# Optimization experiments

Hardware: AMD Instinct MI355X
Metric: run time of the kernel (lower is better)

Reference implementation:

```python
import jax, jax.numpy as jnp
from jax import lax
import numpy as np

D_MODEL = 2048
BATCH = 4
SEQ = 4096
DEPTH = 4

GRID_W = 64
CTX_LEN = 256
EPS = 1e-6
N_MOD = 6

MLA_HEADS = 8
MLA_NOPE = 128
MLA_ROPE = 64
MLA_V = 128
MLA_QK = MLA_NOPE + MLA_ROPE
Q_LORA = 512
KV_LORA = 256
MLA_WIDTH = MLA_HEADS * MLA_V
ATTN_BLOCK = 128
ROPE_THETA = 10000.0
ROPE_HALF = MLA_ROPE // 2
ROPE_AXIS = MLA_ROPE // 2

GLA_HEADS = 4
GLA_HEAD_K = 128
GLA_HEAD_V = 256
GLA_KEY = GLA_HEADS * GLA_HEAD_K
GLA_WIDTH = GLA_HEADS * GLA_HEAD_V
GK_RANK = 16
GK_NORMALIZER = 16.0
GLA_CHUNK = 64

MIX_WIDTH = MLA_WIDTH + GLA_WIDTH
IN_SPLITS = (Q_LORA, KV_LORA, MLA_ROPE, GLA_KEY, GLA_KEY, GLA_WIDTH, GLA_WIDTH, GK_RANK, GK_RANK)
IN_COLS = sum(IN_SPLITS)

PEER_HEADS = 8
PEER_DKEY = 256
N_KEYS = 128
N_EXPERTS = N_KEYS * N_KEYS
PEER_TOPK = 16
PEER_BLOCK = 128


def rmsnorm(x, g):
    xf = x.astype(jnp.float32)
    y = xf * lax.rsqrt(jnp.mean(xf * xf, axis=-1, keepdims=True) + EPS)
    return (y * g.astype(jnp.float32)).astype(x.dtype)


def modulate(x, g, shift, scale):
    return rmsnorm(x, g) * (1 + scale) + shift


def axial_rope_tables(t, dtype):
    rows = t // GRID_W
    row = jnp.repeat(jnp.arange(rows, dtype=jnp.float32), GRID_W)
    col = jnp.tile(jnp.arange(GRID_W, dtype=jnp.float32), rows)
    inv_freq = 1.0 / (ROPE_THETA ** (jnp.arange(0, ROPE_AXIS, 2, dtype=jnp.float32) / ROPE_AXIS))
    ang = jnp.concatenate([row[:, None] * inv_freq, col[:, None] * inv_freq], axis=-1)
    return jnp.cos(ang).astype(dtype), jnp.sin(ang).astype(dtype)


def apply_rope(x, cos, sin):
    x1, x2 = x[..., :ROPE_HALF], x[..., ROPE_HALF:]
    cos = cos[None, :, None, :]
    sin = sin[None, :, None, :]
    return jnp.concatenate([x1 * cos - x2 * sin, x1 * sin + x2 * cos], axis=-1)


def mixer_projections(h, w_in, q_norm_g, kv_norm_g, w_uq, w_ukv, w_gk2, b_gk, rope):
    b, t, _ = h.shape
    splits = [int(i) for i in np.cumsum(IN_SPLITS[:-1])]
    c_q, c_kv, k_r, gq, gk, gv, gg, lr_f, lr_b = jnp.split(h @ w_in, splits, axis=-1)
    q = (rmsnorm(c_q, q_norm_g) @ w_uq).reshape(b, t, MLA_HEADS, MLA_QK)
    kv = (rmsnorm(c_kv, kv_norm_g) @ w_ukv).reshape(b, t, MLA_HEADS, MLA_NOPE + MLA_V)
    q_nope, q_rope = q[..., :MLA_NOPE], q[..., MLA_NOPE:]
    k_nope, v = kv[..., :MLA_NOPE], kv[..., MLA_NOPE:]
    k_rope = k_r[:, :, None, :]
    if rope is not None:
        cos, sin = rope
        q_rope = apply_rope(q_rope, cos, sin)
        k_rope = apply_rope(k_rope, cos, sin)
    q = jnp.concatenate([q_nope, q_rope], axis=-1)
    k = jnp.concatenate([k_nope, jnp.broadcast_to(k_rope, (b, t, MLA_HEADS, MLA_ROPE))], axis=-1)

    def heads(z, d):
        return z.reshape(b, t, GLA_HEADS, d).transpose(0, 2, 1, 3)

    def log_decay(lr, i):
        z = (lr @ w_gk2[i] + b_gk[i]).astype(jnp.float32)
        return heads(jax.nn.log_sigmoid(z) / GK_NORMALIZER, GLA_HEAD_K)

    gla = (heads(gq, GLA_HEAD_K) * (GLA_HEAD_K ** -0.5), heads(gk, GLA_HEAD_K), heads(gv, GLA_HEAD_V),
           log_decay(lr_f, 0), log_decay(lr_b, 1), gg)
    return (q, k, v), gla


def attend(q, k, v):
    s = jnp.einsum('bqhd,bkhd->bhqk', q, k).astype(jnp.float32) * (MLA_QK ** -0.5)
    p = jax.nn.softmax(s, axis=-1).astype(v.dtype)
    return jnp.einsum('bhqk,bkhd->bqhd', p, v)


def latent_attention(q, k_all, v_all):
    b, t, h, d = q.shape
    nb = t // ATTN_BLOCK
    qb = q.reshape(b, nb, ATTN_BLOCK, h, d).transpose(1, 0, 2, 3, 4)
    ob = lax.map(lambda blk: attend(blk, k_all, v_all), qb)
    return ob.transpose(1, 0, 2, 3, 4).reshape(b, t, h * MLA_V)


def gla_chunked(q, k, v, loga, s0):
    b, h, t, dk = q.shape
    dv = v.shape[-1]
    n = t // GLA_CHUNK
    f32 = jnp.float32
    qc = q.reshape(b, h, n, GLA_CHUNK, dk).astype(f32)
    kc = k.reshape(b, h, n, GLA_CHUNK, dk).astype(f32)
    vc = v.reshape(b, h, n, GLA_CHUNK, dv).astype(f32)
    cum = jnp.cumsum(loga.reshape(b, h, n, GLA_CHUNK, dk).astype(f32), axis=3)
    last = cum[..., -1:, :]
    q_dec = qc * jnp.exp(cum)
    k_dec = kc * jnp.exp(-cum)
    k_end = kc * jnp.exp(last - cum)
    mask = jnp.tril(jnp.ones((GLA_CHUNK, GLA_CHUNK), dtype=bool))
    a = jnp.where(mask, jnp.einsum('bhncd,bhnjd->bhncj', q_dec, k_dec), 0.0)
    o_intra = jnp.einsum('bhncj,bhnje->bhnce', a, vc)
    ds = jnp.einsum('bhncd,bhnce->bhnde', k_end, vc)
    decay = jnp.exp(last[..., 0, :])

    def step(s, inp):
        dec_n, ds_n = inp
        return dec_n[..., None] * s + ds_n, s

    s_final, s_enter = lax.scan(step, s0.astype(f32), (jnp.moveaxis(decay, 2, 0), jnp.moveaxis(ds, 2, 0)))
    s_enter = jnp.moveaxis(s_enter, 0, 2)
    o = o_intra + jnp.einsum('bhncd,bhnde->bhnce', q_dec, s_enter)
    return o.reshape(b, h, t, dv), s_final


def gla_bidirectional(q, k, v, loga_f, loga_b, s0_f, s0_b):
    o_f, s_f = gla_chunked(q, k, v, loga_f, s0_f)
    flip = lambda z: jnp.flip(z, axis=2)
    o_b, s_b = gla_chunked(flip(q), flip(k), flip(v), flip(loga_b), s0_b)
    return o_f + flip(o_b), s_f, s_b


def gla_output(o, gg, norm_g):
    b, h, t, dv = o.shape
    o = rmsnorm(o.transpose(0, 2, 1, 3), norm_g).reshape(b, t, GLA_WIDTH)
    return (o * jax.nn.silu(gg)).astype(gg.dtype)


def token_mixer(h_lat, h_ctx, rope, w_in, q_norm_g, kv_norm_g, w_uq, w_ukv, w_gk2, b_gk,
                gla_norm_g, w_out, ctx_out):
    b, t, _ = h_lat.shape
    (q_l, k_l, v_l), gla_l = mixer_projections(h_lat, w_in, q_norm_g, kv_norm_g, w_uq, w_ukv, w_gk2, b_gk, rope)
    (q_c, k_c, v_c), gla_c = mixer_projections(h_ctx, w_in, q_norm_g, kv_norm_g, w_uq, w_ukv, w_gk2, b_gk, None)
    k_all = jnp.concatenate([k_c, k_l], axis=1)
    v_all = jnp.concatenate([v_c, v_l], axis=1)
    mla_l = latent_attention(q_l, k_all, v_all)
    zeros = jnp.zeros((b, GLA_HEADS, GLA_HEAD_K, GLA_HEAD_V), jnp.float32)
    o_c, s_f, s_b = gla_bidirectional(*gla_c[:5], zeros, zeros)
    o_l, _, _ = gla_bidirectional(*gla_l[:5], s_f, s_b)
    y_lat = jnp.concatenate([mla_l, gla_output(o_l, gla_l[5], gla_norm_g)], axis=-1) @ w_out
    if not ctx_out:
        return y_lat, None
    mla_c = attend(q_c, k_c, v_c).reshape(b, h_ctx.shape[1], MLA_WIDTH)
    y_ctx = jnp.concatenate([mla_c, gla_output(o_c, gla_c[5], gla_norm_g)], axis=-1) @ w_out
    return y_lat, y_ctx


def peer_block(h, w_query, sub_keys, expert_u, expert_v):
    m = h.shape[0]
    q = (h @ w_query).reshape(m, PEER_HEADS, 2, PEER_DKEY // 2)
    s1 = jnp.einsum('mhd,hkd->mhk', q[:, :, 0], sub_keys[0]).astype(jnp.float32)
    s2 = jnp.einsum('mhd,hkd->mhk', q[:, :, 1], sub_keys[1]).astype(jnp.float32)
    s1t, i1 = lax.top_k(s1, PEER_TOPK)
    s2t, i2 = lax.top_k(s2, PEER_TOPK)
    cand = (s1t[..., :, None] + s2t[..., None, :]).reshape(m, PEER_HEADS, PEER_TOPK * PEER_TOPK)
    cand_idx = (i1[..., :, None] * N_KEYS + i2[..., None, :]).reshape(m, PEER_HEADS, PEER_TOPK * PEER_TOPK)
    top_s, pos = lax.top_k(cand, PEER_TOPK)
    idx = jnp.take_along_axis(cand_idx, pos, axis=-1)
    gate = jax.nn.softmax(top_s, axis=-1).astype(h.dtype)
    act = jax.nn.gelu(jnp.einsum('mhkd,md->mhk', expert_u[idx], h)) * gate
    return jnp.einsum('mhk,mhkd->md', act, expert_v[idx])


def peer(h, w_query, sub_keys, expert_u, expert_v):
    b, t, d = h.shape
    hb = h.reshape(-1, PEER_BLOCK, d)
    out = lax.map(lambda blk: peer_block(blk, w_query, sub_keys, expert_u, expert_v), hb)
    return out.reshape(b, t, d)


def setup_inputs(seed: int = 0) -> dict:
    key = jax.random.key(seed)
    ks = jax.random.split(key, 22)
    f32 = jnp.float32
    nrm = lambda k, shape, s: jax.random.normal(k, shape, f32) * s
    gain = lambda k, shape: 1.0 + 0.02 * jax.random.normal(k, shape, f32)
    L, D = DEPTH, D_MODEL
    return {
        'x': nrm(ks[0], (BATCH, SEQ, D), 1.0),
        'c': nrm(ks[1], (BATCH, D), 1.0),
        'ctx': nrm(ks[2], (BATCH, CTX_LEN, D), 1.0),
        'c_ctx': nrm(ks[3], (D,), 1.0),
        'w_ada': nrm(ks[4], (L, D, N_MOD * D), 0.5 * D ** -0.5),
        'b_ada': nrm(ks[5], (L, N_MOD * D), 0.02),
        'norm_mix_g': gain(ks[6], (L, D)),
        'norm_ffn_g': gain(ks[7], (L, D)),
        'w_in': nrm(ks[8], (L, D, IN_COLS), D ** -0.5),
        'q_norm_g': gain(ks[9], (L, Q_LORA)),
        'kv_norm_g': gain(ks[10], (L, KV_LORA)),
        'w_uq': nrm(ks[11], (L, Q_LORA, MLA_HEADS * MLA_QK), Q_LORA ** -0.5),
        'w_ukv': nrm(ks[12], (L, KV_LORA, MLA_HEADS * (MLA_NOPE + MLA_V)), KV_LORA ** -0.5),
        'w_gk2': nrm(ks[13], (L, 2, GK_RANK, GLA_KEY), GK_RANK ** -0.5),
        'b_gk': nrm(ks[14], (L, 2, GLA_KEY), 0.1),
        'gla_norm_g': gain(ks[15], (L, GLA_HEAD_V)),
        'w_out': nrm(ks[16], (L, MIX_WIDTH, D), MIX_WIDTH ** -0.5),
        'w_query': nrm(ks[17], (L, D, PEER_HEADS * PEER_DKEY), D ** -0.5),
        'sub_keys': nrm(ks[18], (L, 2, PEER_HEADS, N_KEYS, PEER_DKEY // 2), (PEER_DKEY // 2) ** -0.5),
        'expert_u': nrm(ks[19], (L, N_EXPERTS, D), D ** -0.5),
        'expert_v': nrm(ks[20], (L, N_EXPERTS, D), D ** -0.5),
# ... rest of the reference not shown
```

## Files before the change

### kernel.hip

```cpp
#include <hip/hip_runtime.h>
#include <cstdio>
#include <cstdint>

#ifndef MK_MULTI
#define MK_MULTI 0
#endif

#define GAS __attribute__((address_space(1)))
#define LAS __attribute__((address_space(3)))
typedef unsigned short bf16_t;
typedef short bf16x8 __attribute__((ext_vector_type(8)));
typedef short s16x4 __attribute__((ext_vector_type(4)));
typedef float f32x2 __attribute__((ext_vector_type(2)));
typedef float f32x4 __attribute__((ext_vector_type(4)));
typedef float f32x16 __attribute__((ext_vector_type(16)));
typedef unsigned u32x2 __attribute__((ext_vector_type(2)));
typedef unsigned u32x4 __attribute__((ext_vector_type(4)));
typedef __bf16 bf16v2 __attribute__((ext_vector_type(2)));
typedef unsigned u32x6 __attribute__((ext_vector_type(6)));
typedef float f32x32 __attribute__((ext_vector_type(32)));
typedef __bf16 bf16x32v __attribute__((ext_vector_type(32)));
typedef unsigned u32x16 __attribute__((ext_vector_type(16)));

constexpr int DM = 2048, NB = 4, SEQ = 4096, CTX = 256, RPB = SEQ + CTX, NTOK = NB * RPB, DEPTH = 4;
// ... 1067 lines not shown
#pragma unroll
        for (int d = k >> 1; d > 0; d >>= 1)
#pragma unroll
            for (int i = 0; i < N; ++i) { const int p = i ^ d; if (p > i) { const bool desc = ((i & k) == 0) || (k == N); const unsigned lo = a[i] < a[p] ? a[i] : a[p], hi = a[i] < a[p] ? a[p] : a[i]; a[i] = desc ? hi : lo; a[p] = desc ? lo : hi; } }
}
__device__ __forceinline__ void tk_scores(unsigned char* ws, LAS float* S, int l, int u, int half, int kb0, int nkb, int lane) {
    const int tile = u >> 3, h = u & 7, r0 = tile * 64, r32 = lane & 31, hi = lane >> 5;
    const bf16_t* qp = (const bf16_t*)(ws + WS_QP) + (size_t)(r0 + r32) * DM + h * 256 + half * 128 + 8 * hi;
    bf16x8 q0[8], q1[8];
#pragma unroll
    for (int ks = 0; ks < 8; ++ks) { q0[ks] = *(const bf16x8*)(qp + ks * 16); q1[ks] = *(const bf16x8*)(qp + (size_t)32 * DM + ks * 16); }
    for (int kb = kb0; kb < kb0 + nkb; ++kb) {
        const bf16_t* kp = (const bf16_t*)(ws + WS_SUBK) + ((size_t)((l * 2 + half) * 8 + h) * 128 + kb * 32 + r32) * 128 + 8 * hi;
        f32x16 a0, a1;
#pragma unroll
        for (int r = 0; r < 16; ++r) { a0[r] = 0.f; a1[r] = 0.f; }
#pragma unroll
        for (int ks = 0; ks < 8; ++ks) { const bf16x8 kk = *(const bf16x8*)(kp + ks * 16);
            a0 = __builtin_amdgcn_mfma_f32_32x32x16_bf16(q0[ks], kk, a0, 0, 0, 0); a1 = __builtin_amdgcn_mfma_f32_32x32x16_bf16(q1[ks], kk, a1, 0, 0, 0); }
#pragma unroll
        for (int r = 0; r < 16; ++r) { S[crow(r, hi) * TK_SSTR + half * 128 + kb * 32 + r32] = a0[r]; S[(32 + crow(r, hi)) * TK_SSTR + half * 128 + kb * 32 + r32] = a1[r]; }
    }
}
__device__ __forceinline__ void peer_topk_phase(const Ptrs& A, LAS unsigned char* L, int l, int wave, int bid, int G) { asm volatile("" : "+s"(wave));
    unsigned char* ws = A.ws(); LAUNDER_G(ws);
    const int NU = (NTOK / 64) * 8;
    LAS float* TV = (LAS float*)(L + TK_TV); LAS int* TI = (LAS int*)(L + TK_TI); LAS int* TAB = (LAS int*)(L + TK_TAB);
    { const int lane = lane_id(); const int tid = wave * 64 + lane;
      if (bid < NU) tk_scores(ws, (LAS float*)(L + TK_S), l, bid, wave >> 2, wave & 3, 1, lane);
      if (tid < 50) { int row = 0;
#pragma unroll
          for (int i = 1; i < 16; ++i) row = tid >= TK_COFF[i] ? i : row;
          int base = 0;
#pragma unroll
          for (int i = 1; i < 16; ++i) base = row == i ? TK_COFF[i] : base;
          TAB[tid] = row * 16 + (tid - base); } }
    __syncthreads();
    int n = 0;
    for (int u = bid; u < NU; u += G, ++n) {
        const int lane = lane_id(); const int tid = wave * 64 + lane;
        const int tile = u >> 3, h = u & 7, r0 = tile * 64;
        LAS float* S = (LAS float*)(L + TK_S + (n & 1) * TK_SBYTES);
    {
        const int item = tid >> 2, q = tid & 3, tok = item & 63, half = item >> 6;
        unsigned k0[16], k1[16];
#pragma unroll
        for (int j = 0; j < 4; ++j) { const f32x4 x = *(const LAS f32x4*)(S + tok * TK_SSTR + half * 128 + q * 32 + j * 4), y = *(const LAS f32x4*)(S + tok * TK_SSTR + half * 128 + q * 32 + 16 + j * 4);
            const int ib = 127 - (q * 32 + 4 * j);
            k0[4 * j] = (f2mono(x.x) & ~127u) | (unsigned)ib; k0[4 * j + 1] = (f2mono(x.y) & ~127u) | (unsigned)(ib - 1); k0[4 * j + 2] = (f2mono(x.z) & ~127u) | (unsigned)(ib - 2); k0[4 * j + 3] = (f2mono(x.w) & ~127u) | (unsigned)(ib - 3);
            k1[4 * j] = (f2mono(y.x) & ~127u) | (unsigned)(ib - 16); k1[4 * j + 1] = (f2mono(y.y) & ~127u) | (unsigned)(ib - 17); k1[4 * j + 2] = (f2mono(y.z) & ~127u) | (unsigned)(ib - 18); k1[4 * j + 3] = (f2mono(y.w) & ~127u) | (unsigned)(ib - 19); }
        bitonic_sort_desc<16>(k0); bitonic_sort_desc<16>(k1);
#pragma unroll
        for (int i = 0; i < 16; ++i) k0[i] = k0[i] > k1[15 - i] ? k0[i] : k1[15 - i];
        bitonic_merge_desc<16>(k0);
#pragma unroll
        for (int o = 1; o < 4; o <<= 1) {
#pragma unroll
            for (int i = 0; i < 16; ++i) k1[i] = (unsigned)shx_i((int)k0[i], o);
#pragma unroll
            for (int i = 0; i < 16; ++i) k0[i] = k0[i] > k1[15 - i] ? k0[i] : k1[15 - i];
            bitonic_merge_desc<16>(k0); }
#pragma unroll
        for (int i = 0; i < 16; ++i) if ((i >> 2) == q) { const int idx = 127 - (int)(k0[i] & 127u); TI[(tok * 2 + half) * 16 + i] = idx; TV[(tok * 2 + half) * 16 + i] = S[tok * TK_SSTR + half * 128 + idx]; }
    }
    __syncthreads();
        if (wave >= 4) { if (u + G < NU) tk_scores(ws, (LAS float*)(L + TK_S + ((n + 1) & 1) * TK_SBYTES), l, u + G, (wave - 4) >> 1, ((wave - 4) & 1) * 2, 2, lane); }
        else
    {
        const int tok = tid >> 2, q = tid & 3;
        unsigned ck[13];
#pragma unroll
        for (int sl = 0; sl < 13; ++sl) { const int n = 4 * sl + q; unsigned key = 0u;
            if (n < 50) { const int code = TAB[n]; const float sum = TV[(tok * 2) * 16 + (code >> 4)] + TV[(tok * 2 + 1) * 16 + (code & 15)]; key = (f2mono(sum) & ~63u) | (unsigned)(63 - n); }
            ck[sl] = key; }
        unsigned win[4] = {0u, 0u, 0u, 0u};
#pragma unroll
        for (int pass = 0; pass < 16; ++pass) {
            unsigned best = ck[0];
#pragma unroll
            for (int sl = 1; sl < 13; ++sl) best = ck[sl] > best ? ck[sl] : best;
#pragma unroll
            for (int o = 1; o < 4; o <<= 1) { const unsigned ob = (unsigned)shx_i((int)best, o); best = ob > best ? ob : best; }
#pragma unroll
            for (int sl = 0; sl < 13; ++sl) ck[sl] = ck[sl] == best ? 0u : ck[sl];
            if ((pass >> 2) == q) win[pass & 3] = best;
        }
        float sm[4]; int ex_idx[4];
#pragma unroll
        for (int w = 0; w < 4; ++w) { const int n = 63 - (int)(win[w] & 63u); const int code = TAB[n]; const int i = code >> 4, j = code & 15;
            sm[w] = TV[(tok * 2) * 16 + i] + TV[(tok * 2 + 1) * 16 + j]; ex_idx[w] = TI[(tok * 2) * 16 + i] * 128 + TI[(tok * 2 + 1) * 16 + j]; }
        const float mx = DPP_F(sm[0], 0x00);
        float ex[4], den = 0.f;
#pragma unroll
        for (int w = 0; w < 4; ++w) { ex[w] = __expf(sm[w] - mx); den += ex[w]; }
        den += shx_f(den, 1); den += shx_f(den, 2);
        const float inv = 1.0f / den;
        int* IDX = (int*)(ws + WS_IDX) + (size_t)(r0 + tok) * 128 + h * 16 + 4 * q; float* GATE = (float*)(ws + WS_GATE) + (size_t)(r0 + tok) * 128 + h * 16 + 4 * q;
        *(u32x4*)IDX = (u32x4){(unsigned)ex_idx[0], (unsigned)ex_idx[1], (unsigned)ex_idx[2], (unsigned)ex_idx[3]};
        *(f32x4*)GATE = (f32x4){ex[0] * inv, ex[1] * inv, ex[2] * inv, ex[3] * inv};
    }
    __syncthreads();
    }
}

__device__ __forceinline__ float gelu_tanh(float x) { const float y = 0.7978845608028654f * (x + 0.044715f * x * x * x); const float t = 1.f - 2.f * __builtin_amdgcn_rcpf(__expf(2.f * y) + 1.f); return 0.5f * x * (1.f + t); }
#ifndef PEER_NEB
#define PEER_NEB 4
#endif
#ifndef PEER_NEC
#define PEER_NEC 4
#endif
template <int NTK>
__device__ __forceinline__ void peer_tokens(const Ptrs& A, unsigned char* ws, const int (&rows)[NTK], int l, int lane) {
    constexpr int NE = PEER_NEB / NTK, NEC = PEER_NEC / NTK;
    const unsigned char* EU = ws + WS_EU + (size_t)l * NEXP * EROW; const unsigned char* EV = ws + WS_EV + (size_t)l * NEXP * EROW;
    const float* SU = (const float*)(ws + WS_SU) + (size_t)l * NEXP; const float* SV = (const float*)(ws + WS_SV) + (size_t)l * NEXP;
    const float* MOD = (const float*)(ws + WS_MOD);
    int hq[NTK][8]; float hoff[NTK]; float out[NTK][32]; unsigned k_lo[NTK], k_hi[NTK]; float g_lo[NTK], g_hi[NTK], s_lo[NTK], s_hi[NTK];
    { const int lane = lane_id();
#pragma unroll
    for (int t = 0; t < NTK; ++t) { const int r = rows[t];
        const bf16_t* hrow = (const bf16_t*)(ws + WS_H) + (size_t)r * DM;
        u32x2 hb[8]; float am = 0.f;
#pragma unroll
        for (int i = 0; i < 8; ++i) { hb[i] = *(const u32x2*)(hrow + (lane + 64 * i) * 4);
            am = fmaxf(am, fmaxf(fmaxf(fabsf(bflo(hb[i].x)), fabsf(bfhi(hb[i].x))), fmaxf(fabsf(bflo(hb[i].y)), fabsf(bfhi(hb[i].y))))); }
        am = wave_max(am);
        const float hs = am > 0.f ? am * (1.0f / 127.0f) : 1.0f, hinv = 1.0f / hs; int hsum = 0;
#pragma unroll
        for (int i = 0; i < 8; ++i) { const int q0 = (int)rintf(bflo(hb[i].x) * hinv), q1 = (int)rintf(bfhi(hb[i].x) * hinv), q2 = (int)rintf(bflo(hb[i].y) * hinv), q3 = (int)rintf(bfhi(hb[i].y) * hinv);
            hsum += (q0 + q1) + (q2 + q3);
            hq[t][i] = (int)(((unsigned)q0 & 255u) | (((unsigned)q1 & 255u) << 8) | (((unsigned)q2 & 255u) << 16) | ((unsigned)q3 << 24)); }
        hsum = wave_sum_i(hsum);
        hoff[t] = 7.5f * (float)hsum;
        const int* ip = (const int*)(ws + WS_IDX) + (size_t)r * 128; const float* gp = (const float*)(ws + WS_GATE) + (size_t)r * 128;
        const int i_lo = ip[lane], i_hi = ip[64 + lane]; g_lo[t] = gp[lane] * SV[i_lo]; g_hi[t] = gp[64 + lane] * SV[i_hi]; s_lo[t] = SU[i_lo] * hs; s_hi[t] = SU[i_hi] * hs;
        unsigned kl = ((unsigned)i_lo << 7) | (unsigned)lane, kh = ((unsigned)i_hi << 7) | (unsigned)(64 + lane);
#pragma unroll
        for (int k = 2; k <= 128; k <<= 1)
#pragma unroll
            for (int d = k >> 1; d > 0; d >>= 1) {
                if (d == 64) { const unsigned a = kl < kh ? kl : kh, c = kl < kh ? kh : kl; kl = a; kh = c; }
                else { const unsigned o0 = (unsigned)shx_i((int)kl, d), o1 = (unsigned)shx_i((int)kh, d);
                    const bool up0 = k == 128 ? true : (k == 64 ? true : ((lane & k) == 0)), up1 = k == 128 ? true : (k == 64 ? false : ((lane & k) == 0));
                    const bool lowhalf = (lane & d) == 0;
                    const unsigned mn0 = kl < o0 ? kl : o0, mx0 = kl < o0 ? o0 : kl, mn1 = kh < o1 ? kh : o1, mx1 = kh < o1 ? o1 : kh;
                    kl = (lowhalf == up0) ? mn0 : mx0; kh = (lowhalf == up1) ? mn1 : mx1; } }
        k_lo[t] = kl; k_hi[t] = kh;
#pragma unroll
        for (int jj = 0; jj < 32; ++jj) out[t][jj] = 0.f;
    }
    }
    const unsigned l16 = (unsigned)lane_id() * 16u;
    for (int k0 = 0; k0 < 128; k0 += NE) {
        float gt[NTK][NE], su[NTK][NE]; u32x4 ua[NTK][NE], va[NTK][NE];
#pragma unroll
        for (int t = 0; t < NTK; ++t)
#pragma unroll
            for (int k = 0; k < NE; ++k) { const int kk = k0 + k;
                const unsigned key = (unsigned)__builtin_amdgcn_readlane((int)(kk < 64 ? k_lo[t] : k_hi[t]), kk & 63); const int ps = (int)(key & 127u), e = (int)(key >> 7);
                gt[t][k] = __builtin_bit_cast(float, __builtin_amdgcn_readlane(__builtin_bit_cast(int, ps < 64 ? g_lo[t] : g_hi[t]), ps & 63));
                ua[t][k] = *(const u32x4*)((EU + (size_t)e * EROW) + l16); va[t][k] = *(const u32x4*)((EV + (size_t)e * EROW) + l16);
                su[t][k] = __builtin_bit_cast(float, __builtin_amdgcn_readlane(__builtin_bit_cast(int, ps < 64 ? s_lo[t] : s_hi[t]), ps & 63)); }
#pragma unroll
        for (int sub = 0; sub < NE; sub += NEC) {
        int si[NTK][NEC];
#pragma unroll
        for (int t = 0; t < NTK; ++t)
#pragma unroll
            for (int k = 0; k < NEC; ++k) { const u32x4 pa = ua[t][sub + k]; const unsigned pw[4] = {pa.x, pa.y, pa.z, pa.w};
                int a0 = 0, a1 = 0;
#pragma unroll
                for (int w = 0; w < 4; ++w) { a0 = __builtin_amdgcn_sdot4((int)(pw[w] & 0x0F0F0F0Fu), hq[t][2 * w], a0, false); a1 = __builtin_amdgcn_sdot4((int)((pw[w] >> 4) & 0x0F0F0F0Fu), hq[t][2 * w + 1], a1, false); }
                si[t][k] = a0 + a1; }
#define PEER_DPP_STEP(ctrl) _Pragma("unroll") for (int t = 0; t < NTK; ++t) _Pragma("unroll") for (int k = 0; k < NEC; ++k) si[t][k] += __builtin_amdgcn_update_dpp(0, si[t][k], ctrl, 0xF, 0xF, true);
        PEER_DPP_STEP(0xB1) PEER_DPP_STEP(0x4E) PEER_DPP_STEP(0x141) PEER_DPP_STEP(0x140)
#undef PEER_DPP_STEP
#pragma unroll
        for (int t = 0; t < NTK; ++t)
#pragma unroll
            for (int k = 0; k < NEC; ++k) si[t][k] = (__builtin_amdgcn_readlane(si[t][k], 0) + __builtin_amdgcn_readlane(si[t][k], 16)) + (__builtin_amdgcn_readlane(si[t][k], 32) + __builtin_amdgcn_readlane(si[t][k], 48));
#pragma unroll
        for (int t = 0; t < NTK; ++t)
#pragma unroll
            for (int k = 0; k < NEC; ++k) { const float s = ((float)si[t][k] - hoff[t]) * su[t][sub + k];
                const float act = gelu_tanh(s) * gt[t][sub + k];
                const u32x4 pa = va[t][sub + k]; const unsigned pw[4] = {pa.x, pa.y, pa.z, pa.w};
#pragma unroll
                for (int w = 0; w < 4; ++w) {
                    const f32x2 f0 = __builtin_amdgcn_cvt_scalef32_pk_f32_fp4(pw[w], 1.0f, 0), f1 = __builtin_amdgcn_cvt_scalef32_pk_f32_fp4(pw[w], 1.0f, 1), f2 = __builtin_amdgcn_cvt_scalef32_pk_f32_fp4(pw[w], 1.0f, 2), f3 = __builtin_amdgcn_cvt_scalef32_pk_f32_fp4(pw[w], 1.0f, 3);
                    out[t][8 * w + 0] = fmaf(act, f0.x, out[t][8 * w + 0]); out[t][8 * w + 1] = fmaf(act, f0.y, out[t][8 * w + 1]); out[t][8 * w + 2] = fmaf(act, f1.x, out[t][8 * w + 2]); out[t][8 * w + 3] = fmaf(act, f1.y, out[t][8 * w + 3]);
                    out[t][8 * w + 4] = fmaf(act, f2.x, out[t][8 * w + 4]); out[t][8 * w + 5] = fmaf(act, f2.y, out[t][8 * w + 5]); out[t][8 * w + 6] = fmaf(act, f3.x, out[t][8 * w + 6]); out[t][8 * w + 7] = fmaf(act, f3.y, out[t][8 * w + 7]); } }
        __builtin_amdgcn_sched_barrier(0);
        }
    }
    const int lane_e = lane_id();
#pragma unroll
    for (int t = 0; t < NTK; ++t) { const int r = rows[t]; const int b = r / RPB, j = r - b * RPB; const bool isctx = j < CTX;
        float* xrow = (float*)(ws + WS_XRES) + (size_t)r * DM; const int mr = isctx ? 4 : b;
        const float* gf = MOD + ((size_t)l * 5 + mr) * NMOD + 5 * DM;
        float ss = 0.f;
#pragma unroll
        for (int i = 0; i < 8; ++i) { const int col = (lane_e + 64 * i) * 4; const f32x4 g4 = *(const f32x4*)(gf + col); f32x4 x4 = *(const f32x4*)(xrow + col);
            x4.x += g4.x * out[t][4 * i]; x4.y += g4.y * out[t][4 * i + 1]; x4.z += g4.z * out[t][4 * i + 2]; x4.w += g4.w * out[t][4 * i + 3];
            out[t][4 * i] = x4.x; out[t][4 * i + 1] = x4.y; out[t][4 * i + 2] = x4.z; out[t][4 * i + 3] = x4.w;
            ss += (x4.x * x4.x + x4.y * x4.y) + (x4.z * x4.z + x4.w * x4.w); }
        ss = wave_sum(ss); const float rstd = 1.0f / sqrtf(ss * (1.0f / DM) + EPS);
        if (l < DEPTH - 1) {
            const float* mp = MOD + ((size_t)(l + 1) * 5 + mr) * NMOD; const float* gn = A.in(6) + (l + 1) * DM; bf16_t* hw = (bf16_t*)(ws + WS_H) + (size_t)r * DM;
#pragma unroll
            for (int i = 0; i < 8; ++i) { const int col = (lane_e + 64 * i) * 4;
                *(f32x4*)(xrow + col) = (f32x4){out[t][4 * i], out[t][4 * i + 1], out[t][4 * i + 2], out[t][4 * i + 3]};
                const f32x4 g4 = *(const f32x4*)(gn + col), sh = *(const f32x4*)(mp + col), sc = *(const f32x4*)(mp + DM + col);
                *(u32x2*)(hw + col) = (u32x2){cvt_pk((out[t][4 * i] * rstd * g4.x) * (1.f + sc.x) + sh.x, (out[t][4 * i + 1] * rstd * g4.y) * (1.f + sc.y) + sh.y),
                                              cvt_pk((out[t][4 * i + 2] * rstd * g4.z) * (1.f + sc.z) + sh.z, (out[t][4 * i + 3] * rstd * g4.w) * (1.f + sc.w) + sh.w)}; }
        } else {
            float* orow = A.out() + ((size_t)b * SEQ + (j - CTX)) * DM; const float* fg = A.in(21);
#pragma unroll
            for (int i = 0; i < 8; ++i) { const int col = (lane_e + 64 * i) * 4; const f32x4 g4 = *(const f32x4*)(fg + col);
                *(f32x4*)(orow + col) = (f32x4){out[t][4 * i] * rstd * g4.x, out[t][4 * i + 1] * rstd * g4.y, out[t][4 * i + 2] * rstd * g4.z, out[t][4 * i + 3] * rstd * g4.w}; }
        }
    }
}
#ifndef PEER_NTK
#define PEER_NTK 2
#endif
__device__ __forceinline__ void peer_rows(const Ptrs& A, LAS unsigned char* L, unsigned xcc, int l, int wave, int bid, int G) { asm volatile("" : "+s"(wave));
    unsigned char* ws = A.ws(); LAUNDER_G(ws); const int gw = bid + G * wave, NGW = G * NWAVES;
    for (int r = gw; r < NTOK; ) {
        const int lane = lane_id();
        int rr[3] = {-1, -1, -1}; int n = 0;
#pragma unroll
        for (int t = 0; t < PEER_NTK; ++t) { while (r < NTOK && rr[t] < 0) { if (!(l == DEPTH - 1 && (r % RPB) < CTX)) { rr[t] = r; ++n; } r += NGW; } }
        if (n == 0) break;
        if (PEER_NTK >= 3 && n == 3) { const int rows[3] = {rr[0], rr[1], rr[2]}; peer_tokens<3>(A, ws, rows, l, lane); }
        else if (PEER_NTK >= 2 && n >= 2) { const int rows[2] = {rr[0], rr[1]}; peer_tokens<2>(A, ws, rows, l, lane); }
        else { const int rows[1] = {rr[0]}; peer_tokens<1>(A, ws, rows, l, lane); }
    }
}

__device__ __forceinline__ void norm2_rows(const Ptrs& A, int l, int wave, int bid, int G) { asm volatile("" : "+s"(wave)); const int lane = lane_id();
    unsigned char* ws = A.ws(); LAUNDER_G(ws); const int gw = bid + G * wave, NGW = G * NWAVES; const float* MOD = (const float*)(ws + WS_MOD);
    for (int r = gw; r < NTOK; r += NGW) {
        float v[4][8]; row_load_f32((const float*)(ws + WS_XRES) + (size_t)r * DM, lane, v);
        const float rstd = row_rstd(v); const float* mp = MOD + ((size_t)l * 5 + modrow(r)) * NMOD;
        norm_mod_store(v, rstd, A.in(7) + l * DM, mp + 3 * DM, mp + 4 * DM, (bf16_t*)(ws + WS_H) + (size_t)r * DM, lane);
    }
}

constexpr int PH_P0A = 0, PH_P0B = 1, PH_L0 = 2, NPL = 9, N_PHASES = PH_L0 + DEPTH * NPL;
__global__ void __launch_bounds__(NTHR, 2) mk_fwd(Args args) {
    extern __shared__ __attribute__((aligned(16))) unsigned char lds_raw[];
    LAS unsigned char* L = (LAS unsigned char*)lds_raw;
    const int wave = __builtin_amdgcn_readfirstlane(threadIdx.x >> 6), bid = blockIdx.x, G = gridDim.x;
    if (wave == 0) { const int ln = lane_id(); if (ln < 16) ((LAS unsigned*)(L + LDS_CTL_OFF))[ln] = 0u;
        if (ln == 0) { LAS unsigned long long* pt = (LAS unsigned long long*)(L + LDS_CTL_OFF + 64);
#pragma unroll
            for (int i = 0; i < 22; ++i) pt[i] = (unsigned long long)(uintptr_t)args.in[i];
            pt[22] = (unsigned long long)(uintptr_t)args.out; pt[23] = (unsigned long long)(uintptr_t)args.ws; } }
    __syncthreads();
    const Ptrs PT{L};
    unsigned* ctl = (unsigned*)(PT.ws() + WS_CTL);
    XcdBarrier bar; bar.bar = ctl + CW_BAR; bar.x = 0; bar.st = nullptr; bar.wv = (unsigned)wave;
#if !MK_MULTI
    bar = xcd_barrier_post(ctl + CW_BAR, (volatile LAS unsigned*)(L + LDS_CTL_OFF) + 8);
    bar.wv = (unsigned)wave;
#endif
    const int lo = args.ph_lo, hi = args.ph_hi;
#ifndef PH_MASK
#define PH_MASK 0x7ff
#endif
#define PHSEL(n) (((PH_MASK) >> (n)) & 1)
#define IN(k) (lo <= (k) && (k) < hi)
#if MK_MULTI
#define SEAM(k) do { } while (0)
#else
#define SEAM(k) do { if (IN(k) && IN((k) + 1)) xcd_barrier(bar); } while (0)
#endif
    if (PHSEL(0) && IN(PH_P0A)) p0a(PT, L, wave, bid, G);
    SEAM(PH_P0A);
    if (PHSEL(1) && IN(PH_P0B)) p0b(PT, wave, bid, G);
    SEAM(PH_P0B);
    for (int l = 0; l < DEPTH; ++l) {
        const int pb = PH_L0 + l * NPL;
        if (PHSEL(2) && IN(pb + 0)) {
            unsigned char* ws = PT.ws(); LAUNDER_G(ws);
            pg8::Gemm g{(const bf16_t*)(ws + WS_H), (const bf16_t*)(ws + WS_WIN) + (size_t)l * PW * DM, NTOK, PW, DM, DM, DM};
            pg8::StaticOrder S; S.init(NTOK, PW, G, bid);
            pg8::EpiBf16<0> E{(bf16_t*)(ws + WS_P), PW, nullptr, 0, 0, 1.f};
#ifndef DBL_GIN
#define DBL_GIN 1
#endif
            for (int rep = 0; rep < DBL_GIN; ++rep)
            pg8::gemm_phase<pg8::EpiBf16<0>, pg8::StaticOrder, true, true>(L, g, S, E, wave);
#ifndef DBL_SIDE
#define DBL_SIDE 1
#endif
            for (int rep = 0; rep < DBL_SIDE; ++rep)
            side_gemm(PT, L, l, wave, bid, G);
        }
        SEAM(pb + 0);
        if (PHSEL(3) && IN(pb + 1)) {
            unsigned char* ws = PT.ws(); LAUNDER_G(ws);
#ifndef NO_THIN
            thin_rows(PT, l, wave, bid, G);
#endif
#ifndef NO_G1
#ifndef DBL_GLA
#define DBL_GLA 1
#endif
#ifndef DBL_G1
#define DBL_G1 DBL_GLA
#endif
            for (int rep = 0; rep < DBL_G1; ++rep)
            for (int u = bid; u < NGU; u += G) gla_g1(PT, L, l, u, wave);
#endif
        }
        SEAM(pb + 1);
        if (PHSEL(4) && IN(pb + 2)) {
            unsigned char* ws = PT.ws(); LAUNDER_G(ws);
#ifndef NO_UQ
            { pg8::Gemm g{(const bf16_t*)(ws + WS_P) + P_CQ, (const bf16_t*)(ws + WS_WUQ) + (size_t)l * 1536 * 512, NTOK, 1536, 512, PW, 512};
              pg8::StaticOrder S; S.init(NTOK, 1536, G, bid);
              pg8::EpiQRope E{(bf16_t*)(ws + WS_Q), (const float*)(ws + WS_ROPE), (const float*)(ws + WS_ROPE) + SEQ * 32};
              pg8::gemm_phase<pg8::EpiQRope, pg8::StaticOrder, true, true>(L, g, S, E, wave); }
#endif
#ifndef NO_UKV
            { pg8::Gemm g{(const bf16_t*)(ws + WS_P) + P_CKV, (const bf16_t*)(ws + WS_WUKV) + (size_t)l * 2048 * 256, NTOK, 2048, 256, PW, 256};
              pg8::LatentOrder S; S.init(2048, G, bid);
              pg8::EpiBf16<0> E{(bf16_t*)(ws + WS_KV), 2048, nullptr, 0, 0, 1.f};
              pg8::gemm_phase<pg8::EpiBf16<0>, pg8::LatentOrder, true, true>(L, g, S, E, wave);
              bf16_t* KVo = (bf16_t*)(ws + WS_KV);
              ctx_gemm(L, (const bf16_t*)(ws + WS_P) + P_CKV, PW, (const bf16_t*)(ws + WS_WUKV) + (size_t)l * 2048 * 256, 256, 2048, 256, wave, bid, G, [=](int row, int col, float v) { KVo[(size_t)row * 2048 + col] = f2bf_safe(v); }); }
#endif
#ifndef NO_G2
#ifndef DBL_G2
#define DBL_G2 DBL_GLA
#endif
            for (int rep = 0; rep < DBL_G2; ++rep) gla_g2(PT, wave, bid, G);
#endif
        }
        SEAM(pb + 2);
        if (PHSEL(5) && IN(pb + 3)) {
            unsigned char* ws = PT.ws(); LAUNDER_G(ws);
            const bf16_t* Q = (const bf16_t*)(ws + WS_Q); const bf16_t* KV = (const bf16_t*)(ws + WS_KV); const bf16_t* KR = (const bf16_t*)(ws + WS_KR); bf16_t* MIX = (bf16_t*)(ws + WS_MIX);
            const int nau = NB * 8 * 16 + (l < DEPTH - 1 ? NB * 8 : 0);
// ... 88 lines not shown
```

Measured before the change: 8.621 ms.

## Split PEER expert loop into separate score pass and value-accumulate pass

The fused per-expert loop that loaded both U and V expert rows, computed the int4 dot score, applied GELU and accumulated V now runs as two passes. The first pass loads only U rows, computes all 128 scores, and packs them into lanes with v_writelane. Gate and scale factors are then gathered vectorially with ds_bpermute and GELU runs once per lane instead of per expert. The second pass loads only V rows and accumulates with a readlane-broadcast activation. This lowers register pressure and scalar readlane overhead, at the cost of reading the key list twice and using inline asm that touches m0.

```diff
diff --git a/kernel.hip b/kernel.hip
--- a/kernel.hip
+++ b/kernel.hip
@@ -1243,46 +1243,80 @@
     }
     }
     const unsigned l16 = (unsigned)lane_id() * 16u;
-    for (int k0 = 0; k0 < 128; k0 += NE) {
-        float gt[NTK][NE], su[NTK][NE]; u32x4 ua[NTK][NE], va[NTK][NE];
-#pragma unroll
-        for (int t = 0; t < NTK; ++t)
-#pragma unroll
-            for (int k = 0; k < NE; ++k) { const int kk = k0 + k;
-                const unsigned key = (unsigned)__builtin_amdgcn_readlane((int)(kk < 64 ? k_lo[t] : k_hi[t]), kk & 63); const int ps = (int)(key & 127u), e = (int)(key >> 7);
-                gt[t][k] = __builtin_bit_cast(float, __builtin_amdgcn_readlane(__builtin_bit_cast(int, ps < 64 ? g_lo[t] : g_hi[t]), ps & 63));
-                ua[t][k] = *(const u32x4*)((EU + (size_t)e * EROW) + l16); va[t][k] = *(const u32x4*)((EV + (size_t)e * EROW) + l16);
-                su[t][k] = __builtin_bit_cast(float, __builtin_amdgcn_readlane(__builtin_bit_cast(int, ps < 64 ? s_lo[t] : s_hi[t]), ps & 63)); }
-#pragma unroll
-        for (int sub = 0; sub < NE; sub += NEC) {
-        int si[NTK][NEC];
-#pragma unroll
-        for (int t = 0; t < NTK; ++t)
-#pragma unroll
-            for (int k = 0; k < NEC; ++k) { const u32x4 pa = ua[t][sub + k]; const unsigned pw[4] = {pa.x, pa.y, pa.z, pa.w};
-                int a0 = 0, a1 = 0;
-#pragma unroll
-                for (int w = 0; w < 4; ++w) { a0 = __builtin_amdgcn_sdot4((int)(pw[w] & 0x0F0F0F0Fu), hq[t][2 * w], a0, false); a1 = __builtin_amdgcn_sdot4((int)((pw[w] >> 4) & 0x0F0F0F0Fu), hq[t][2 * w + 1], a1, false); }
-                si[t][k] = a0 + a1; }
-#define PEER_DPP_STEP(ctrl) _Pragma("unroll") for (int t = 0; t < NTK; ++t) _Pragma("unroll") for (int k = 0; k < NEC; ++k) si[t][k] += __builtin_amdgcn_update_dpp(0, si[t][k], ctrl, 0xF, 0xF, true);
-        PEER_DPP_STEP(0xB1) PEER_DPP_STEP(0x4E) PEER_DPP_STEP(0x141) PEER_DPP_STEP(0x140)
+    float a_lo[NTK], a_hi[NTK];
+    {
+        int sa_lo[NTK], sa_hi[NTK];
+#pragma unroll
+        for (int t = 0; t < NTK; ++t) { sa_lo[t] = 0; sa_hi[t] = 0; }
+        constexpr int NU = 8 / NTK;
+        for (int k0 = 0; k0 < 128; k0 += NU) {
+            u32x4 ua[NTK][NU];
+#pragma unroll
+            for (int t = 0; t < NTK; ++t)
+#pragma unroll
+                for (int k = 0; k < NU; ++k) { const int kk = k0 + k;
+                    const int e = (int)((unsigned)__builtin_amdgcn_readlane((int)(kk < 64 ? k_lo[t] : k_hi[t]), kk & 63) >> 7);
+                    ua[t][k] = *(const u32x4*)((EU + (size_t)e * EROW) + l16); }
+#pragma unroll
+            for (int sub = 0; sub < NU; sub += 4 / NTK) {
+                constexpr int NC = 4 / NTK; int si[NTK][NC];
+#pragma unroll
+                for (int t = 0; t < NTK; ++t)
+#pragma unroll
+                    for (int k = 0; k < NC; ++k) { const u32x4 pa = ua[t][sub + k]; const unsigned pw[4] = {pa.x, pa.y, pa.z, pa.w};
+                        int a0 = 0, a1 = 0;
+#pragma unroll
+                        for (int w = 0; w < 4; ++w) { a0 = __builtin_amdgcn_sdot4((int)(pw[w] & 0x0F0F0F0Fu), hq[t][2 * w], a0, false); a1 = __builtin_amdgcn_sdot4((int)((pw[w] >> 4) & 0x0F0F0F0Fu), hq[t][2 * w + 1], a1, false); }
+                        si[t][k] = a0 + a1; }
+#define PEER_DPP_STEP(ctrl) _Pragma("unroll") for (int t = 0; t < NTK; ++t) _Pragma("unroll") for (int k = 0; k < NC; ++k) si[t][k] += __builtin_amdgcn_update_dpp(0, si[t][k], ctrl, 0xF, 0xF, true);
+                PEER_DPP_STEP(0xB1) PEER_DPP_STEP(0x4E) PEER_DPP_STEP(0x141) PEER_DPP_STEP(0x140)
 #undef PEER_DPP_STEP
 #pragma unroll
-        for (int t = 0; t < NTK; ++t)
-#pragma unroll
-            for (int k = 0; k < NEC; ++k) si[t][k] = (__builtin_amdgcn_readlane(si[t][k], 0) + __builtin_amdgcn_readlane(si[t][k], 16)) + (__builtin_amdgcn_readlane(si[t][k], 32) + __builtin_amdgcn_readlane(si[t][k], 48));
-#pragma unroll
-        for (int t = 0; t < NTK; ++t)
-#pragma unroll
-            for (int k = 0; k < NEC; ++k) { const float s = ((float)si[t][k] - hoff[t]) * su[t][sub + k];
-                const float act = gelu_tanh(s) * gt[t][sub + k];
-                const u32x4 pa = va[t][sub + k]; const unsigned pw[4] = {pa.x, pa.y, pa.z, pa.w};
-#pragma unroll
-                for (int w = 0; w < 4; ++w) {
-                    const f32x2 f0 = __builtin_amdgcn_cvt_scalef32_pk_f32_fp4(pw[w], 1.0f, 0), f1 = __builtin_amdgcn_cvt_scalef32_pk_f32_fp4(pw[w], 1.0f, 1), f2 = __builtin_amdgcn_cvt_scalef32_pk_f32_fp4(pw[w], 1.0f, 2), f3 = __builtin_amdgcn_cvt_scalef32_pk_f32_fp4(pw[w], 1.0f, 3);
-                    out[t][8 * w + 0] = fmaf(act, f0.x, out[t][8 * w + 0]); out[t][8 * w + 1] = fmaf(act, f0.y, out[t][8 * w + 1]); out[t][8 * w + 2] = fmaf(act, f1.x, out[t][8 * w + 2]); out[t][8 * w + 3] = fmaf(act, f1.y, out[t][8 * w + 3]);
-                    out[t][8 * w + 4] = fmaf(act, f2.x, out[t][8 * w + 4]); out[t][8 * w + 5] = fmaf(act, f2.y, out[t][8 * w + 5]); out[t][8 * w + 6] = fmaf(act, f3.x, out[t][8 * w + 6]); out[t][8 * w + 7] = fmaf(act, f3.y, out[t][8 * w + 7]); } }
-        __builtin_amdgcn_sched_barrier(0);
+                for (int t = 0; t < NTK; ++t)
+#pragma unroll
+                    for (int k = 0; k < NC; ++k) { const int kk = k0 + sub + k;
+                        const int tot = (__builtin_amdgcn_readlane(si[t][k], 0) + __builtin_amdgcn_readlane(si[t][k], 16)) + (__builtin_amdgcn_readlane(si[t][k], 32) + __builtin_amdgcn_readlane(si[t][k], 48));
+                        const int wl = kk & 63;
+                        unsigned keep;
+                        if (kk < 64) asm volatile("s_mov_b32 %1, m0\n\ts_mov_b32 m0, %3\n\tv_writelane_b32 %0, %2, m0\n\ts_mov_b32 m0, %1" : "+v"(sa_lo[t]), "=&s"(keep) : "s"(tot), "s"(wl));
+                        else asm volatile("s_mov_b32 %1, m0\n\ts_mov_b32 m0, %3\n\tv_writelane_b32 %0, %2, m0\n\ts_mov_b32 m0, %1" : "+v"(sa_hi[t]), "=&s"(keep) : "s"(tot), "s"(wl)); }
+                __builtin_amdgcn_sched_barrier(0);
+            }
+        }
+        const int lane = lane_id();
+#pragma unroll
+        for (int t = 0; t < NTK; ++t) {
+            const int ps_lo = (int)(k_lo[t] & 127u), ps_hi = (int)(k_hi[t] & 127u);
+#define BPF(idx, v) __builtin_bit_cast(float, __builtin_amdgcn_ds_bpermute(((idx) & 63) << 2, __builtin_bit_cast(int, (v))))
+            const float su_l0 = BPF(ps_lo, s_lo[t]), su_l1 = BPF(ps_lo, s_hi[t]), su_h0 = BPF(ps_hi, s_lo[t]), su_h1 = BPF(ps_hi, s_hi[t]);
+            const float gt_l0 = BPF(ps_lo, g_lo[t]), gt_l1 = BPF(ps_lo, g_hi[t]), gt_h0 = BPF(ps_hi, g_lo[t]), gt_h1 = BPF(ps_hi, g_hi[t]);
+#undef BPF
+            const float su_l = ps_lo < 64 ? su_l0 : su_l1, su_h = ps_hi < 64 ? su_h0 : su_h1, gt_l = ps_lo < 64 ? gt_l0 : gt_l1, gt_h = ps_hi < 64 ? gt_h0 : gt_h1;
+            a_lo[t] = gelu_tanh(((float)sa_lo[t] - hoff[t]) * su_l) * gt_l;
+            a_hi[t] = gelu_tanh(((float)sa_hi[t] - hoff[t]) * su_h) * gt_h; }
+        (void)lane;
+    }
+    {
+        constexpr int NV = 8 / NTK;
+        for (int k0 = 0; k0 < 128; k0 += NV) {
+            u32x4 va[NTK][NV];
+#pragma unroll
+            for (int t = 0; t < NTK; ++t)
+#pragma unroll
+                for (int k = 0; k < NV; ++k) { const int kk = k0 + k;
+                    const int e = (int)((unsigned)__builtin_amdgcn_readlane((int)(kk < 64 ? k_lo[t] : k_hi[t]), kk & 63) >> 7);
+                    va[t][k] = *(const u32x4*)((EV + (size_t)e * EROW) + l16); }
+#pragma unroll
+            for (int t = 0; t < NTK; ++t)
+#pragma unroll
+                for (int k = 0; k < NV; ++k) { const int kk = k0 + k; if (((t * NV + k) & 1) == 0) __builtin_amdgcn_sched_barrier(0);
+                    const float act = __builtin_bit_cast(float, __builtin_amdgcn_readlane(__builtin_bit_cast(int, kk < 64 ? a_lo[t] : a_hi[t]), kk & 63));
+                    const u32x4 pa = va[t][k]; const unsigned pw[4] = {pa.x, pa.y, pa.z, pa.w};
+#pragma unroll
+                    for (int w = 0; w < 4; ++w) {
+                        const f32x2 f0 = __builtin_amdgcn_cvt_scalef32_pk_f32_fp4(pw[w], 1.0f, 0), f1 = __builtin_amdgcn_cvt_scalef32_pk_f32_fp4(pw[w], 1.0f, 1), f2 = __builtin_amdgcn_cvt_scalef32_pk_f32_fp4(pw[w], 1.0f, 2), f3 = __builtin_amdgcn_cvt_scalef32_pk_f32_fp4(pw[w], 1.0f, 3);
+                        out[t][8 * w + 0] = fmaf(act, f0.x, out[t][8 * w + 0]); out[t][8 * w + 1] = fmaf(act, f0.y, out[t][8 * w + 1]); out[t][8 * w + 2] = fmaf(act, f1.x, out[t][8 * w + 2]); out[t][8 * w + 3] = fmaf(act, f1.y, out[t][8 * w + 3]);
+                        out[t][8 * w + 4] = fmaf(act, f2.x, out[t][8 * w + 4]); out[t][8 * w + 5] = fmaf(act, f2.y, out[t][8 * w + 5]); out[t][8 * w + 6] = fmaf(act, f3.x, out[t][8 * w + 6]); out[t][8 * w + 7] = fmaf(act, f3.y, out[t][8 * w + 7]); } }
         }
     }
     const int lane_e = lane_id();
```

New measurement: 8.426 ms. 1.02x faster.
